# Kernel optimization log

Measured on AMD Instinct MI355X. Metric: run time of the kernel, lower is better.

## Reference

```python
"""Bidirectional hybrid encoder trunk (Hymba-style parallel head groups), DEPTH layers.

Each layer:
  h = RMSNorm(x)
  one combined input projection h @ w_in -> columns partitioned into
    group A: windowed GQA (8 q heads, 2 kv heads, dim 64, +/-128 window, learned per-head sink logit)
    group B: differential attention (4 heads, q/k halves of dim 64, values of dim 128, learned lambda)
  QK-norm (per-head RMSNorm) + rotary (theta 1e4, full head dim) on all q/k
  group outputs concatenated over heads -> one output projection -> residual add
  h = RMSNorm(x); ConvGLU channel mixer: up-proj -> centred depthwise conv (width 3) on gate branch
    -> SiLU(gate) * value -> down-proj -> residual add
Input  x: (BATCH, SEQ, D_MODEL) float32; per-layer parameters stacked on a leading DEPTH axis.
Output:   (BATCH, SEQ, D_MODEL).
"""
import math
import jax, jax.numpy as jnp
from jax import lax
import numpy as np

D_MODEL = 1024
BATCH = 8
SEQ = 2048
DEPTH = 2

HEAD_DIM = 64
SWA_Q_HEADS = 8
SWA_KV_HEADS = 2
WINDOW = 128
BLOCK = 128
DIFF_HEADS = 4
DIFF_QK_DIM = 64
DIFF_V_DIM = 2 * DIFF_QK_DIM
D_FF = ((8 * D_MODEL // 3 + 127) // 128) * 128
CONV_WIDTH = 3
ROPE_THETA = 10000.0
EPS = 1e-6
NEG = -1e30

SWA_Q = SWA_Q_HEADS * HEAD_DIM
SWA_KV = SWA_KV_HEADS * HEAD_DIM
DIFF_Q = DIFF_HEADS * 2 * DIFF_QK_DIM
DIFF_V = DIFF_HEADS * DIFF_V_DIM
IN_COLS = SWA_Q + 2 * SWA_KV + 2 * DIFF_Q + DIFF_V
MIX_WIDTH = SWA_Q + DIFF_V


def rmsnorm(x, g):
    xf = x.astype(jnp.float32)
    y = xf * lax.rsqrt(jnp.mean(xf * xf, axis=-1, keepdims=True) + EPS)
    return (y * g.astype(jnp.float32)).astype(x.dtype)


def rope_tables(seq, dim):
    inv = 1.0 / (ROPE_THETA ** (jnp.arange(0, dim, 2, dtype=jnp.float32) / dim))
    ang = jnp.arange(seq, dtype=jnp.float32)[:, None] * inv[None, :]
    return jnp.cos(ang), jnp.sin(ang)


def apply_rope(x, cos, sin):
    x1, x2 = jnp.split(x.astype(jnp.float32), 2, axis=-1)
    c = cos[None, :, None, :]
    s = sin[None, :, None, :]
    return jnp.concatenate([x1 * c - x2 * s, x2 * c + x1 * s], axis=-1).astype(x.dtype)


def windowed_gqa_sink(q, k, v, sink):
    B, S, Hq, D = q.shape
    Hkv = k.shape[2]
    G = Hq // Hkv
    nb = S // BLOCK
    qb = q.reshape(B, nb, BLOCK, Hkv, G, D)

    def band(t):
        tp = jnp.pad(t, ((0, 0), (BLOCK, BLOCK), (0, 0), (0, 0)))
        tb = tp.reshape(B, nb + 2, BLOCK, Hkv, D)
        return jnp.concatenate([tb[:, :-2], tb[:, 1:-1], tb[:, 2:]], axis=2)

    kb, vb = band(k), band(v)
    scores = jnp.einsum('bnqhgd,bnkhd->bnhgqk', qb, kb,
                        preferred_element_type=jnp.float32) * (D ** -0.5)
    qpos = jnp.arange(nb)[:, None] * BLOCK + jnp.arange(BLOCK)[None, :]
    kpos = (jnp.arange(nb)[:, None] - 1) * BLOCK + jnp.arange(3 * BLOCK)[None, :]
    rel = kpos[:, None, :] - qpos[:, :, None]
    valid = (jnp.abs(rel) <= WINDOW) & (kpos[:, None, :] >= 0) & (kpos[:, None, :] < S)
    scores = jnp.where(valid[None, :, None, None], scores, NEG)
    sink_l = sink.astype(jnp.float32).reshape(Hkv, G)[None, None, :, :, None, None]
    m = jnp.maximum(jnp.max(scores, axis=-1, keepdims=True), sink_l)
    p = jnp.exp(scores - m)
    p = p / (jnp.sum(p, axis=-1, keepdims=True) + jnp.exp(sink_l - m))
    out = jnp.einsum('bnhgqk,bnkhd->bnqhgd', p.astype(v.dtype), vb)
    return out.reshape(B, S, Hq, D)


def diff_attention(q, k, v, lam):
    B, S, H, _, Dk = q.shape
    nb = S // BLOCK
    qb = jnp.moveaxis(q.reshape(B, nb, BLOCK, H, 2, Dk), 1, 0)
    scale = Dk ** -0.5

    def one_block(qi):
        s = jnp.einsum('bqhcd,bkhcd->bhcqk', qi, k,
                       preferred_element_type=jnp.float32) * scale
        p = jax.nn.softmax(s, axis=-1)
        w = p[:, :, 0] - lam * p[:, :, 1]
        return jnp.einsum('bhqk,bkhd->bqhd', w.astype(v.dtype), v)

    out = lax.map(one_block, qb)
    return jnp.moveaxis(out, 0, 1).reshape(B, S, H, v.shape[-1])


def centred_dwconv(x, w, b):
    S = x.shape[1]
    half = CONV_WIDTH // 2
    xp = jnp.pad(x, ((0, 0), (half, half), (0, 0)))
    out = b
    for j in range(CONV_WIDTH):
        out = out + xp[:, j:j + S, :] * w[j]
    return out


def setup_inputs(seed: int = 0) -> dict:
    key = jax.random.key(seed)
    ks = jax.random.split(key, 20)
    f32 = jnp.float32
    nrm = lambda k, shp, sc: jax.random.normal(k, shp, f32) * sc
    L = DEPTH
    return {
        "x": nrm(ks[0], (BATCH, SEQ, D_MODEL), 1.0),
        "g_attn": 1.0 + nrm(ks[1], (L, D_MODEL), 0.02),
        "w_in": nrm(ks[2], (L, D_MODEL, IN_COLS), D_MODEL ** -0.5),
        "qn_a": 1.0 + nrm(ks[3], (L, HEAD_DIM), 0.02),
        "kn_a": 1.0 + nrm(ks[4], (L, HEAD_DIM), 0.02),
        "sink": nrm(ks[5], (L, SWA_Q_HEADS), 0.5),
        "qn_b": 1.0 + nrm(ks[6], (L, DIFF_QK_DIM), 0.02),
        "kn_b": 1.0 + nrm(ks[7], (L, DIFF_QK_DIM), 0.02),
        "lq1": nrm(ks[8], (L, DIFF_QK_DIM), 0.1),
        "lk1": nrm(ks[9], (L, DIFF_QK_DIM), 0.1),
        "lq2": nrm(ks[10], (L, DIFF_QK_DIM), 0.1),
        "lk2": nrm(ks[11], (L, DIFF_QK_DIM), 0.1),
        "subln": 1.0 + nrm(ks[12], (L, DIFF_V_DIM), 0.02),
        "w_out": nrm(ks[13], (L, MIX_WIDTH, D_MODEL), MIX_WIDTH ** -0.5),
        "g_ffn": 1.0 + nrm(ks[14], (L, D_MODEL), 0.02),
        "w_up": nrm(ks[15], (L, D_MODEL, 2 * D_FF), D_MODEL ** -0.5),
        "conv_w": nrm(ks[16], (L, CONV_WIDTH, D_FF), CONV_WIDTH ** -0.5),
        "conv_b": nrm(ks[17], (L, D_FF), 0.02),
        "w_down": nrm(ks[18], (L, D_FF, D_MODEL), D_FF ** -0.5),
    }


def reference(x, g_attn, w_in, qn_a, kn_a, sink, qn_b, kn_b, lq1, lk1, lq2, lk2,
              subln, w_out, g_ffn, w_up, conv_w, conv_b, w_down):
    B, S, _ = x.shape
    cos_a, sin_a = rope_tables(S, HEAD_DIM)
    cos_b, sin_b = rope_tables(S, DIFF_QK_DIM)
    offs = np.cumsum([SWA_Q, SWA_KV, SWA_KV, DIFF_Q, DIFF_Q]).tolist()
    for l in range(DEPTH):
        lambda_init = 0.8 - 0.6 * math.exp(-0.3 * l)
        h = rmsnorm(x, g_attn[l])
        proj = jnp.einsum('bsd,dc->bsc', h, w_in[l])
        qa, ka, va, qb, kb, vb = jnp.split(proj, offs, axis=-1)
        qa = apply_rope(rmsnorm(qa.reshape(B, S, SWA_Q_HEADS, HEAD_DIM), qn_a[l]), cos_a, sin_a)
        ka = apply_rope(rmsnorm(ka.reshape(B, S, SWA_KV_HEADS, HEAD_DIM), kn_a[l]), cos_a, sin_a)
        va = va.reshape(B, S, SWA_KV_HEADS, HEAD_DIM)
        ya = windowed_gqa_sink(qa, ka, va, sink[l])
        qb = apply_rope(rmsnorm(qb.reshape(B, S, 2 * DIFF_HEADS, DIFF_QK_DIM), qn_b[l]), cos_b, sin_b)
        kb = apply_rope(rmsnorm(kb.reshape(B, S, 2 * DIFF_HEADS, DIFF_QK_DIM), kn_b[l]), cos_b, sin_b)
        qb = qb.reshape(B, S, DIFF_HEADS, 2, DIFF_QK_DIM)
        kb = kb.reshape(B, S, DIFF_HEADS, 2, DIFF_QK_DIM)
        vb = vb.reshape(B, S, DIFF_HEADS, DIFF_V_DIM)
        lam = (jnp.exp(jnp.sum(lq1[l].astype(jnp.float32) * lk1[l].astype(jnp.float32)))
               - jnp.exp(jnp.sum(lq2[l].astype(jnp.float32) * lk2[l].astype(jnp.float32)))
               + lambda_init)
        yb = diff_attention(qb, kb, vb, lam)
        yb = rmsnorm(yb, subln[l]) * (1.0 - lambda_init)
        y = jnp.concatenate([ya.reshape(B, S, SWA_Q), yb.reshape(B, S, DIFF_V)], axis=-1)
        x = x + jnp.einsum('bsm,md->bsd', y, w_out[l])
        h = rmsnorm(x, g_ffn[l])
        gate, val = jnp.split(jnp.einsum('bsd,df->bsf', h, w_up[l]), 2, axis=-1)
        gate = centred_dwconv(gate, conv_w[l], conv_b[l])
        x = x + jnp.einsum('bsf,fd->bsd', jax.nn.silu(gate) * val, w_down[l])
    return x
```

## Files before the change

### kernel.hip

```cpp
#include <hip/hip_runtime.h>
#include <hip/hip_cooperative_groups.h>
#include <cstdio>
#include <cstdint>
namespace cg = cooperative_groups;
namespace pg8 {
#define PG8_LAS __attribute__((address_space(3)))
typedef unsigned short bf16_t;
typedef short bf16x8 __attribute__((ext_vector_type(8)));
typedef float f32x4 __attribute__((ext_vector_type(4)));
typedef unsigned u32x4 __attribute__((ext_vector_type(4)));
constexpr int BM = 256, BK = 64, HALF = 128, HTB = HALF * BK * 2  , STAGE_BYTES = 8 * HTB, NXCD = 8, WGM = 8;

__host__ __device__ __forceinline__ int lds_byte(int r, int c) { const int st = (r >> 4) * 2 + (c >> 5), rr = r & 15, cc = c & 31, ob = rr * 64 + cc * 2; return st * 1024 + (ob ^ (((ob >> 9) & 1) << 5)); }
__host__ __device__ __forceinline__ void stage_rc(int b, int& R, int& C) { const int st = b / 1024, sb = b % 1024, swz = sb ^ (((sb >> 9) & 1) << 5); R = (st >> 1) * 16 + swz / 64; C = (st & 1) * 32 + (swz % 64) / 2; }
__host__ __device__ __forceinline__ int perm32(int rho) { const int n = rho >> 4, i = rho & 15; return 8 * (i >> 2) + 4 * n + (i & 3); }

struct Unit { int pm, pn; };
struct Gemm { const bf16_t* A; const bf16_t* Bt; int M, N, K; };

struct StaticOrder {
    int nM, nN, nwg, G, c;
    __host__ __device__ void init(int M, int N, int G_, int c_) { nM = M / BM; nN = N / BM; nwg = nM * nN; G = G_; c = c_; }
    __host__ __device__ bool next(int i, Unit& u) const {
        const long L = (long)i * G + c; if (L >= nwg) return false;
// ... 246 lines not shown
        }
        asm volatile("s_waitcnt lgkmcnt(0)" ::: "memory"); __builtin_amdgcn_s_barrier(); asm volatile("" ::: "memory");
        const int lup = (lane & ~15) | ((fr + 15) & 15), ldn = (lane & ~15) | ((fr + 1) & 15);
        const bool seq_first = (u.pm & 7) == 0, seq_last = (u.pm & 7) == 7;
#pragma unroll
        for (int ai = 0; ai < 2; ++ai) {
            const int chunk = 2 * ai + wr;
#pragma unroll
            for (int n = 0; n < 2; ++n) {
                const int ch = ch0 + 4 * n;
                const f32x4 w0 = *(const f32x4*)(cw + ch), w1 = *(const f32x4*)(cw + FF + ch), w2 = *(const f32x4*)(cw + 2 * FF + ch), bb = *(const f32x4*)(cb + ch);
                const f32x4 above = (chunk > 0) ? *(const LAS f32x4*)(xl + ((chunk - 1) * 2 + 1) * 128 + cl0 + 4 * n) : (f32x4){0.f, 0.f, 0.f, 0.f};
                const f32x4 below = (chunk < 3) ? *(const LAS f32x4*)(xl + ((chunk + 1) * 2 + 0) * 128 + cl0 + 4 * n) : (f32x4){0.f, 0.f, 0.f, 0.f};
                f32x4 Rprev = above, Lcur;
#pragma unroll
                for (int e = 0; e < 4; ++e) Lcur[e] = __shfl(acc[ai][0][0][n][e], ldn);
#pragma unroll
                for (int m = 0; m < 4; ++m) {
                    const int rt = ai * 128 + wr * 64 + m * 16 + fr;
                    const size_t row = (size_t)u.pm * 256 + rt;
                    const f32x4 cur = acc[ai][0][m][n], val = acc[ai][1][m][n];
                    f32x4 Rm, Lnext = below;
#pragma unroll
                    for (int e = 0; e < 4; ++e) { Rm[e] = __shfl(cur[e], lup); if (m < 3) Lnext[e] = __shfl(acc[ai][0][m < 3 ? m + 1 : 3][n][e], ldn); }
                    const f32x4 up = (fr == 0) ? Rprev : Rm, dn = (fr == 15) ? Lnext : Lcur;
                    Rprev = Rm; Lcur = Lnext;
                    const f32x4 pre = bb + w0 * up + w1 * cur + w2 * dn;
                    f32x4 res;
#pragma unroll
                    for (int e = 0; e < 4; ++e) res[e] = silu_f(pre[e]) * val[e];
                    if (rt == 0) {
                        *(f32x4*)(edge + ((size_t)u.pm * 2 + 0) * FF + ch) = cur;
                        if (!seq_first) { float* pp = part + (((size_t)u.pm * 2 + 0) * FF + ch) * 2;
                            *(f32x4*)pp = (f32x4){pre[0], val[0], pre[1], val[1]}; *(f32x4*)(pp + 4) = (f32x4){pre[2], val[2], pre[3], val[3]}; }
                    }
                    if (rt == 255) {
                        *(f32x4*)(edge + ((size_t)u.pm * 2 + 1) * FF + ch) = cur;
                        if (!seq_last) { float* pp = part + (((size_t)u.pm * 2 + 1) * FF + ch) * 2;
                            *(f32x4*)pp = (f32x4){pre[0], val[0], pre[1], val[1]}; *(f32x4*)(pp + 4) = (f32x4){pre[2], val[2], pre[3], val[3]}; }
                    }
                    u32x2 w; w.x = cvt_pk_bf16(res[0], res[1]); w.y = cvt_pk_bf16(res[2], res[3]);
                    *(u32x2*)(ACT + row * FF + ch) = w;
                }
            }
        }
    }
};
namespace att {
typedef __attribute__((ext_vector_type(16))) float f32x16;
typedef __attribute__((ext_vector_type(4))) short s16x4;
typedef short v4i16_t __attribute__((ext_vector_type(4)));
typedef LAS const char* lptr;
__device__ __forceinline__ s16x4 vtr(lptr p) { return __builtin_bit_cast(s16x4, __builtin_amdgcn_ds_read_tr16_b64_v4i16((LAS v4i16_t*)p)); }
__device__ __forceinline__ bf16x8 pack8(const f32x16& s, int b) {
    u32x4 w; w.x = cvt_pk_bf16(s[b], s[b + 1]); w.y = cvt_pk_bf16(s[b + 2], s[b + 3]); w.z = cvt_pk_bf16(s[b + 4], s[b + 5]); w.w = cvt_pk_bf16(s[b + 6], s[b + 7]);
    return __builtin_bit_cast(bf16x8, w);
}
#define MFMA32(a, b, c) __builtin_amdgcn_mfma_f32_32x32x16_bf16((a), (b), (c), 0, 0, 0)

#define LGKM_WAIT(n) asm volatile("s_waitcnt lgkmcnt(" #n ")" ::: "memory")
#define SCHED_FENCE() __builtin_amdgcn_sched_barrier(0)
__device__ __forceinline__ bf16x8 rd128(unsigned addr, int off) { bf16x8 r; asm volatile("ds_read_b128 %0, %1 offset:%c2" : "=&v"(r) : "v"(addr), "i"(off) : "memory"); return r; }
__device__ __forceinline__ s16x4 rdtr(unsigned addr, int off) { s16x4 r; asm volatile("ds_read_b64_tr_b16 %0, %1 offset:%c2" : "=&v"(r) : "v"(addr), "i"(off) : "memory"); return r; }
#define VFRAG(lo, hh) ((bf16x8){lo[0], lo[1], lo[2], lo[3], hh[0], hh[1], hh[2], hh[3]})
constexpr int KROW = 144, VROWD = 320, VROWA = 192;
constexpr int DSTG = 2 * 64 * KROW + 64 * VROWD;
constexpr int ASTG = 64 * KROW + 64 * VROWA;

constexpr int DST3 = 32768;
__device__ __forceinline__ void diff_unit(LAS char* lds, const bf16* __restrict__ QKV, bf16* __restrict__ Y, int b, int h, int qb, float Mb, float lam, const float* __restrict__ subln, float outscale) {
    int tid = threadIdx.x; asm volatile("" : "+v"(tid)); const int lane = tid & 63, w = __builtin_amdgcn_readfirstlane(tid >> 6), q = lane & 31, hi = lane >> 5;
    const int rg = w >> 1, c = w & 1;
    const size_t rowQ = (size_t)b * S + qb * 128 + rg * 32 + q;
    const bf16* qp = QKV + rowQ * NIN + 768 + (2 * h + c) * 64 + hi * 8;
    bf16x8 qf[4];
#pragma unroll
    for (int ds = 0; ds < 4; ++ds) qf[ds] = *(const bf16x8*)(qp + ds * 16);
    const int krow = 8 * w + (lane >> 3), kch = (lane & 7) ^ ((krow >> 1) & 7);
    const int vrow = 4 * w + (lane >> 4), vch = (lane & 15) ^ ((vrow & 3) << 2);
    const bf16* kg = QKV + ((size_t)b * S + krow) * NIN + 1280 + 128 * h + kch * 8;
    const bf16* vg = QKV + ((size_t)b * S + vrow) * NIN + 1792 + 128 * h + vch * 8;
#define DDMA(t, so) do { const size_t o_ = (size_t)(t) * 64 * NIN; LAS unsigned char* d_ = (LAS unsigned char*)lds + (so) + w * 1024; \
        __builtin_amdgcn_global_load_lds((const unsigned*)(kg + o_), (LAS unsigned*)(d_), 16, 0, 0); \
        __builtin_amdgcn_global_load_lds((const unsigned*)(kg + o_ + 64), (LAS unsigned*)(d_ + 8192), 16, 0, 0); \
        __builtin_amdgcn_global_load_lds((const unsigned*)(vg + o_), (LAS unsigned*)(d_ + 16384), 16, 0, 0); \
        __builtin_amdgcn_global_load_lds((const unsigned*)(vg + o_ + 32 * NIN), (LAS unsigned*)(d_ + 16384 + 8192), 16, 0, 0); } while (0)
    f32x16 o[4];
#pragma unroll
    for (int i = 0; i < 4; ++i) o[i] = (f32x16){0.f};
    float l = 0.f;
    constexpr int NT = S / 64;
    DDMA(0, 0); DDMA(1, DST3);
    const unsigned lbase = (unsigned)(size_t)lds;
    unsigned kofs[4], vofs[4];
    { const int sw = (q >> 1) & 7, vq = (lane & 15) >> 2;
#pragma unroll
      for (int ds = 0; ds < 4; ++ds) kofs[ds] = (unsigned)(c * 8192 + q * 128 + (((2 * ds + hi) ^ sw) << 4));
#pragma unroll
      for (int db = 0; db < 4; ++db) vofs[db] = (unsigned)(16384 + (4 * hi + vq) * 256 + ((db ^ vq) << 6) + ((lane >> 4) & 1) * 32 + (lane & 3) * 8); }
    f32x16 negm;
#pragma unroll
    for (int r = 0; r < 16; ++r) negm[r] = -Mb;
    int so_cur = 0, so_nxt2 = 2 * DST3;
    for (int t = 0; t < NT; ++t) {
        asm volatile("s_waitcnt vmcnt(4)" ::: "memory");
        __builtin_amdgcn_s_barrier();
        asm volatile("" ::: "memory");
        { const int tn = (t + 2 < NT) ? t + 2 : NT - 1; DDMA(tn, so_nxt2); }
        const unsigned sb = lbase + so_cur;
        bf16x8 kf[8];
#pragma unroll
        for (int ds = 0; ds < 4; ++ds) { kf[2 * ds] = rd128(sb + kofs[ds], 0); kf[2 * ds + 1] = rd128(sb + kofs[ds], 32 * 128); }
        s16x4 vl[2][4], vh[2][4];
#pragma unroll
        for (int db = 0; db < 4; ++db) { vl[0][db] = rdtr(sb + vofs[db], 0); vh[0][db] = rdtr(sb + vofs[db], 8 * 256); }
        LGKM_WAIT(8); SCHED_FENCE();
        f32x16 s0 = negm, s1 = negm;
#pragma unroll
        for (int ds = 0; ds < 4; ++ds) { s0 = MFMA32(kf[2 * ds], qf[ds], s0); s1 = MFMA32(kf[2 * ds + 1], qf[ds], s1); }
        float ls = 0.f;
#pragma unroll
        for (int r = 0; r < 16; ++r) { s0[r] = __builtin_amdgcn_exp2f(s0[r]); s1[r] = __builtin_amdgcn_exp2f(s1[r]); ls += s0[r] + s1[r]; }
        l += ls;
        bf16x8 pf[4]; pf[0] = pack8(s0, 0); pf[1] = pack8(s0, 8); pf[2] = pack8(s1, 0); pf[3] = pack8(s1, 8);
        SCHED_FENCE();
#pragma unroll
        for (int ks = 0; ks < 4; ++ks) {
            if (ks < 3) {
#pragma unroll
                for (int db = 0; db < 4; ++db) { vl[(ks + 1) & 1][db] = rdtr(sb + vofs[db], (ks + 1) * 16 * 256); vh[(ks + 1) & 1][db] = rdtr(sb + vofs[db], (ks + 1) * 16 * 256 + 8 * 256); }
                LGKM_WAIT(8);
            } else { LGKM_WAIT(0); }
            SCHED_FENCE();
#pragma unroll
            for (int db = 0; db < 4; ++db) o[db] = MFMA32(VFRAG(vl[ks & 1][db], vh[ks & 1][db]), pf[ks], o[db]);
            SCHED_FENCE();
        }
        so_cur = (so_cur == 2 * DST3) ? 0 : so_cur + DST3; so_nxt2 = (so_nxt2 == 2 * DST3) ? 0 : so_nxt2 + DST3;
    }
#undef DDMA
    asm volatile("s_waitcnt vmcnt(0)" ::: "memory");
    __syncthreads();
    l += __shfl_xor(l, 32);
    const float inv = 1.f / l;
    LAS f32x4* xb = (LAS f32x4*)lds + rg * (16 * 64) + lane;
    if (c == 1) {
#pragma unroll
        for (int db = 0; db < 4; ++db)
#pragma unroll
            for (int r4 = 0; r4 < 4; ++r4) xb[(db * 4 + r4) * 64] = (f32x4){o[db][4 * r4], o[db][4 * r4 + 1], o[db][4 * r4 + 2], o[db][4 * r4 + 3]} * inv;
    }
    __syncthreads();
    if (c == 0) {
        float ss = 0.f;
#pragma unroll
        for (int db = 0; db < 4; ++db)
#pragma unroll
            for (int r4 = 0; r4 < 4; ++r4) { const f32x4 ot = xb[(db * 4 + r4) * 64];
#pragma unroll
                for (int e = 0; e < 4; ++e) { const float d = o[db][4 * r4 + e] * inv - lam * ot[e]; o[db][4 * r4 + e] = d; ss += d * d; } }
        ss += __shfl_xor(ss, 32);
        const float rs = rsqrtf(ss * (1.f / 128.f) + EPS) * outscale;
        bf16* yp = Y + rowQ * D + 512 + 128 * h + 4 * hi;
#pragma unroll
        for (int db = 0; db < 4; ++db)
#pragma unroll
            for (int r4 = 0; r4 < 4; ++r4) { const f32x4 gw = *(const f32x4*)(subln + 32 * db + 8 * r4 + 4 * hi);
                u32x2 wv; wv.x = cvt_pk_bf16(o[db][4 * r4] * rs * gw[0], o[db][4 * r4 + 1] * rs * gw[1]); wv.y = cvt_pk_bf16(o[db][4 * r4 + 2] * rs * gw[2], o[db][4 * r4 + 3] * rs * gw[3]);
                *(u32x2*)(yp + 32 * db + 8 * r4) = wv; }
    }
    __syncthreads();
}

__device__ __forceinline__ void swa_unit(LAS char* lds, const bf16* __restrict__ QKV, bf16* __restrict__ Y, int b, int kvh, int n, float Mb, const float* __restrict__ sink) {
    int tid = threadIdx.x; asm volatile("" : "+v"(tid)); const int lane = tid & 63, w = __builtin_amdgcn_readfirstlane(tid >> 6), q = lane & 31, hi = lane >> 5;
    const int head = kvh * 4 + (w >> 1), rb = (w & 1) * 64;
    const size_t rowQ = (size_t)b * S + n * 128 + rb + q;
    bf16x8 qf[2][4];
#pragma unroll
    for (int rg = 0; rg < 2; ++rg)
#pragma unroll
        for (int ds = 0; ds < 4; ++ds) qf[rg][ds] = *(const bf16x8*)(QKV + (rowQ + 32 * rg) * NIN + head * 64 + hi * 8 + ds * 16);
    const int lrow = tid >> 3, lcc = tid & 7;
    const long kp0 = (long)b * S + (long)(n - 1) * 128 + lrow;
    const bf16* kg = QKV + kp0 * NIN + 512 + kvh * 64 + lcc * 8;
    const bf16* vg = QKV + kp0 * NIN + 640 + kvh * 64 + lcc * 8;
    const int kdst = lrow * KROW + lcc * 16, vdst = 64 * KROW + lrow * VROWA + lcc * 16;
    u32x4 st0, st1;
#define ALOAD(t) do { const long o_ = (long)(t) * 64 * NIN; st0 = *(const u32x4*)(kg + o_); st1 = *(const u32x4*)(vg + o_); } while (0)
#define ASTORE(bo) do { *(LAS u32x4*)(lds + (bo) + kdst) = st0; *(LAS u32x4*)(lds + (bo) + vdst) = st1; } while (0)
    f32x16 o[2][2];
// ... 54 lines not shown
        bf16* yp = Y + (rowQ + 32 * rg) * D + head * 64 + 4 * hi;
#pragma unroll
        for (int db = 0; db < 2; ++db)
#pragma unroll
            for (int r4 = 0; r4 < 4; ++r4) { u32x2 wv; wv.x = cvt_pk_bf16(o[rg][db][4 * r4] * inv, o[rg][db][4 * r4 + 1] * inv); wv.y = cvt_pk_bf16(o[rg][db][4 * r4 + 2] * inv, o[rg][db][4 * r4 + 3] * inv);
                *(u32x2*)(yp + 32 * db + 8 * r4) = wv; }
    }
}
}
constexpr size_t MiB = 1u << 20;
constexpr size_t WS_CTL = 0, CTL_BYTES = 65536 + 4 * 65536;
constexpr size_t WS_ROWSQ = 65536;
constexpr int MISC_OFF = 131072 + 4096;
constexpr size_t WS_ROPE = 1 * MiB;
constexpr size_t WS_W = 2 * MiB, W_LAYER = 23 * MiB;
constexpr size_t W_IN = 0, W_OUT = (size_t)NIN * D * 2, W_UP = W_OUT + (size_t)D * D * 2, W_DOWN = W_UP + (size_t)NUP * D * 2;
static_assert(W_DOWN + (size_t)D * FF * 2 <= W_LAYER, "weights");
constexpr size_t WS_H = 48 * MiB;
constexpr size_t WS_QKV = 80 * MiB;
constexpr size_t WS_Y = 152 * MiB;
constexpr size_t WS_ACT = 80 * MiB;
constexpr size_t WS_EDGE = 184 * MiB;
constexpr size_t WS_PART = 186 * MiB;
constexpr size_t WS_END = 190 * MiB;
static_assert(WS_ACT + (size_t)M * FF * 2 <= WS_EDGE && WS_QKV + (size_t)M * NIN * 2 <= WS_Y && WS_Y + (size_t)M * D * 2 <= WS_EDGE, "ws map");

#ifndef REP_P0
#define REP_P0 1
#endif
#ifndef REP_P1
#define REP_P1 1
#endif
#ifndef REP_P3B
#define REP_P3B 1
#endif
#ifndef REP_P4
#define REP_P4 1
#endif
#ifndef ATT_REP
#define ATT_REP 1
#endif
#ifndef REP_P5
#define REP_P5 1
#endif
#ifndef REP_P3
#define REP_P3 1
#endif
#ifndef REP_SYNC
#define REP_SYNC 1
#endif
struct Args {
    const float *x, *g_attn, *w_in, *qn_a, *kn_a, *sink, *qn_b, *kn_b, *lq1, *lk1, *lq2, *lk2, *subln, *w_out, *g_ffn, *w_up, *conv_w, *conv_b, *w_down;
    float* out; unsigned char* ws;
    int rep[8];
};

__device__ __forceinline__ float wave_sum(float v) {
#pragma unroll
    for (int o = 1; o < 64; o <<= 1) v += __shfl_xor(v, o);
    return v;
}
__device__ __forceinline__ float wave_max(float v) {
#pragma unroll
    for (int o = 1; o < 64; o <<= 1) v = fmaxf(v, __shfl_xor(v, o));
    return v;
}
__device__ __forceinline__ unsigned f2bf(float f) { unsigned u = __builtin_bit_cast(unsigned, f); return (u + 0x7fffu + ((u >> 16) & 1u)) >> 16; }
__device__ __forceinline__ unsigned pk2(float lo, float hi) { return f2bf(lo) | (f2bf(hi) << 16); }

__device__ __forceinline__ void transpose_item(const float* __restrict__ W, int K, int N, bf16* __restrict__ WT, LAS float* scr, int kb, int nb, int dnb, int lane, const float* __restrict__ g) {
    const int k0 = 64 * kb, n0 = 32 * nb;
#pragma unroll 8
    for (int i = 0; i < 32; ++i) { const int kk = 2 * i + (lane >> 5); scr[kk * 33 + (lane & 31)] = W[(size_t)(k0 + kk) * N + n0 + (lane & 31)] * (g ? g[k0 + kk] : 1.f); }
    asm volatile("s_waitcnt lgkmcnt(0)" ::: "memory");
    const int c = lane & 7;
#pragma unroll
    for (int j = 0; j < 4; ++j) { const int n = (lane >> 3) + 8 * j; const LAS float* s = scr + (8 * c) * 33 + n;
        u32x4 o; o.x = pk2(s[0 * 33], s[1 * 33]); o.y = pk2(s[2 * 33], s[3 * 33]); o.z = pk2(s[4 * 33], s[5 * 33]); o.w = pk2(s[6 * 33], s[7 * 33]);
        *(u32x4*)(WT + (size_t)(32 * dnb + n) * K + k0 + 8 * c) = o; }
    asm volatile("s_waitcnt lgkmcnt(0)" ::: "memory");
}

__device__ __forceinline__ void convert_rows(const float* __restrict__ x, bf16* __restrict__ out, float* __restrict__ rowsq, int gw, int ngw, int lane) {
    for (int m = gw; m < M; m += ngw) {
        const f32x4* xr = (const f32x4*)(x + (size_t)m * D) + lane; f32x4 v[4]; float s = 0.f;
#pragma unroll
        for (int j = 0; j < 4; ++j) { v[j] = xr[64 * j]; s += dot4(v[j]); }
        s = wave_sum(s);
        if (lane == 0) rowsq[m] = s;
        u32x2* o8 = (u32x2*)(out + (size_t)m * D) + lane;
#pragma unroll
        for (int j = 0; j < 4; ++j) { u32x2 wv; wv.x = pk2(v[j][0], v[j][1]); wv.y = pk2(v[j][2], v[j][3]); o8[64 * j] = wv; }
    }
}

#define XB_TMO      128
#define XB_XCNT(j)  (256  + 64 * (j))
#define XB_XSUB(j)  (1280 + 64 * (j))
#define XB_XGEN(j)  (2304 + 64 * (j))
#define XB_TOP      3328
#define XB_TOPGEN   3392
#define XCD_BAR_WORDS 3456
#define XB_SPIN_CAP (1u << 18)

__device__ __forceinline__ unsigned xb_ld(unsigned* p)              { return __hip_atomic_load(p, __ATOMIC_RELAXED, __HIP_MEMORY_SCOPE_AGENT); }
__device__ __forceinline__ unsigned xb_add(unsigned* p, unsigned v) { return __hip_atomic_fetch_add(p, v, __ATOMIC_RELAXED, __HIP_MEMORY_SCOPE_AGENT); }
__device__ __forceinline__ unsigned xb_xcc_id() { return (unsigned)__builtin_amdgcn_s_getreg((3 << 11) | 20) & 0xFu; }
#define XB_SPIN(cond, bar) do { unsigned _sp = 0; while (cond) { __builtin_amdgcn_s_sleep(1); \
    if ((++_sp & 255u) == 0u) { if (xb_ld(&(bar)[XB_TMO])) break; if (_sp > XB_SPIN_CAP) { atomicAdd(&(bar)[XB_TMO], 1u); break; } } } } while (0)

struct XcdBarrier {
    unsigned* bar; unsigned x;
    volatile LAS unsigned* st;
};
// ... 4 lines not shown
    return b;
}
__device__ __forceinline__ void xcd_barrier_complete(unsigned* bar, unsigned x, unsigned& nloc, unsigned& nx) {
    const unsigned G = gridDim.x * gridDim.y * gridDim.z;
    unsigned sum, cnt, mine, sp = 0u;
    for (;;) {
        sum = 0u; cnt = 0u; mine = 0u;
#pragma unroll
        for (unsigned j = 0; j < 16; ++j) { const unsigned c = xb_ld(&bar[XB_XCNT(j)]); sum += c; cnt += (c > 0u) ? 1u : 0u; mine = (j == x) ? c : mine; }
        if (sum == G) break;
        __builtin_amdgcn_s_sleep(1);
        if ((++sp & 255u) == 0u) { if (xb_ld(&bar[XB_TMO])) break; if (sp > XB_SPIN_CAP) { atomicAdd(&bar[XB_TMO], 1u); break; } }
    }
    nloc = mine > 0u ? mine : 1u; nx = cnt > 0u ? cnt : 1u;
}

__device__ __forceinline__ void xcd_barrier(const XcdBarrier& b) {
    asm volatile("s_waitcnt vmcnt(0)" ::: "memory");
    __syncthreads();
    if (threadIdx.x == 0) {
        unsigned* bar = b.bar;
        __builtin_amdgcn_s_waitcnt(0);
        unsigned nloc = b.st[0], nx = b.st[1];
        if (nloc == 0u) { xcd_barrier_complete(bar, b.x, nloc, nx); b.st[0] = nloc; b.st[1] = nx; }
        const unsigned old = xb_add(&bar[XB_XSUB(b.x)], 1u);
        const unsigned gen = old / nloc;
        if (old + 1u == (gen + 1u) * nloc) {
            __builtin_amdgcn_fence(__ATOMIC_RELEASE, "agent");
            asm volatile("s_waitcnt vmcnt(0)" ::: "memory");
            const unsigned og = xb_add(&bar[XB_TOP], 1u);
            const unsigned tg = og / nx;
            if (og + 1u == (tg + 1u) * nx) xb_add(&bar[XB_TOPGEN], 1u);
            else XB_SPIN(xb_ld(&bar[XB_TOPGEN]) == tg, bar);
            __builtin_amdgcn_fence(__ATOMIC_ACQUIRE, "agent");
            xb_add(&bar[XB_XGEN(b.x)], 1u);
            asm volatile("s_waitcnt vmcnt(0)" ::: "memory");
        } else {
            XB_SPIN(xb_ld(&bar[XB_XGEN(b.x)]) == gen, bar);
            __builtin_amdgcn_fence(__ATOMIC_ACQUIRE, "agent");
            asm volatile("s_waitcnt vmcnt(0)" ::: "memory");
        }
    }
    __syncthreads();
}

__global__ void __launch_bounds__(512, 2) mega_fwd(Args a) {
    extern __shared__ __attribute__((aligned(16))) unsigned char lds_raw[];
    LAS unsigned char* lds = (LAS unsigned char*)lds_raw;
    cg::grid_group grid = cg::this_grid();
    const int tid = threadIdx.x, lane = tid & 63, wave = __builtin_amdgcn_readfirstlane(tid >> 6);
    const int G = gridDim.x, bx = blockIdx.x;
    const int vcu = (G % 8 == 0) ? (bx % 8) * (G / 8) + bx / 8 : bx;
    const int gw = vcu * 8 + wave, ngw = G * 8;
    unsigned char* ws = a.ws;
    float* cosT = (float*)(ws + WS_ROPE); float* sinT = cosT + S * 32;
    bf16* Hb = (bf16*)(ws + WS_H); bf16* QKV = (bf16*)(ws + WS_QKV); bf16* Yb = (bf16*)(ws + WS_Y); bf16* ACT = (bf16*)(ws + WS_ACT);
    float* edge = (float*)(ws + WS_EDGE); float* part = (float*)(ws + WS_PART); float* rowsq = (float*)(ws + WS_ROWSQ);
    volatile LAS unsigned* misc = (volatile LAS unsigned*)(lds + MISC_OFF);
    if (tid < 16) misc[tid] = 0u;
    __syncthreads();
    const XcdBarrier xbar = xcd_barrier_post((unsigned*)(ws + WS_CTL) + 1024, misc);

#define CONVERT_WEIGHTS(L, wv, nwv) do { \
        int lane = threadIdx.x & 63; asm volatile("" : "+v"(lane)); \
        LAS float* scr = (LAS float*)(lds + wave * 16384); \
        constexpr int I_IN = 16 * 72, I_OUT = 16 * 32, I_UP = 16 * 176, I_DOWN = 44 * 32, I_L = I_IN + I_OUT + I_UP + I_DOWN; \
        unsigned char* wl_ = ws + WS_W + (size_t)(L) * W_LAYER; \
        for (int it = (wv); it < I_L; it += (nwv)) { \
            int r = it; \
            if (r < I_IN) { const int kb = r / 72, nb = r % 72; const int pn = nb >> 3, wc = (nb >> 1) & 3, bj = nb & 1; \
                transpose_item(a.w_in + (size_t)(L) * D * NIN, D, NIN, (bf16*)(wl_ + W_IN), scr, kb, nb, 8 * pn + 4 * bj + wc, lane, a.g_attn + (L) * D); continue; } \
            r -= I_IN; \
            if (r < I_OUT) { const int kb = r / 32, nb = r % 32; transpose_item(a.w_out + (size_t)(L) * D * D, D, D, (bf16*)(wl_ + W_OUT), scr, kb, nb, nb, lane, nullptr); continue; } \
            r -= I_OUT; \
            if (r < I_UP) { const int kb = r / 176, nb = r % 176; const int isv = nb >= 88, nn = isv ? nb - 88 : nb; const int dnb = 8 * (nn >> 2) + 4 * isv + (nn & 3); \
                transpose_item(a.w_up + (size_t)(L) * D * NUP, D, NUP, (bf16*)(wl_ + W_UP), scr, kb, nb, dnb, lane, a.g_ffn + (L) * D); continue; } \
            r -= I_UP; \
            { const int kb = r / 32, nb = r % 32; transpose_item(a.w_down + (size_t)(L) * FF * D, FF, D, (bf16*)(wl_ + W_DOWN), scr, kb, nb, nb, lane, nullptr); } \
        } } while (0)
    {
        CONVERT_WEIGHTS(0, gw, ngw);
        for (int i = vcu * 512 + tid; i < S * 32; i += G * 512) {
            const int pos = i >> 5, j = i & 31;
            double inv = 1.0; for (int k = 0; k < j; ++k) inv *= 0.74989420933245582730;
            const double ang = (double)pos * inv;
            const double kq = __builtin_rint(ang * 0.15915494309189533577);
            const double rr = (ang - kq * 6.283185307179586232) - kq * 2.4492935982947064e-16;
            const double r2 = rr * rr;
            double sn = 1.0, cs = 1.0;
#pragma unroll
            for (int k = 12; k >= 1; --k) { sn = 1.0 - sn * r2 / (double)((2 * k) * (2 * k + 1)); cs = 1.0 - cs * r2 / (double)((2 * k - 1) * (2 * k)); }
            cosT[i] = (float)cs; sinT[i] = (float)(sn * rr);
        }
        convert_rows(a.x, Hb, rowsq, gw, ngw, lane);
    }
    asm volatile("s_waitcnt vmcnt(0)" ::: "memory");
    __syncthreads();
    if (tid == 0) { __builtin_amdgcn_fence(__ATOMIC_RELEASE, "agent"); asm volatile("s_waitcnt vmcnt(0)" ::: "memory"); }
    grid.sync();
    if (tid == 0) { __builtin_amdgcn_fence(__ATOMIC_ACQUIRE, "agent"); asm volatile("s_waitcnt vmcnt(0)" ::: "memory"); }
    __syncthreads();

    for (int l = 0; l < DEPTH; ++l) {
        const float lambda_init = 0.8f - 0.6f * __expf(-0.3f * (float)l);
        unsigned char* wl = ws + WS_W + (size_t)l * W_LAYER;
        {
            pg8::Gemm g{Hb, (const bf16*)(wl + W_IN), M, NIN, D}; pg8::StaticOrder So; So.init(M, NIN, G, bx);
            EpiInProj E{QKV, a.qn_a + l * 64, a.kn_a + l * 64, a.qn_b + l * 64, a.kn_b + l * 64, cosT, sinT, rowsq + (size_t)(2 * l) * M};
            for (int rep1 = 0; rep1 < a.rep[1]; ++rep1) pg8::gemm_phase<EpiInProj, pg8::StaticOrder, true, true>(lds, g, So, E);
            if (l == 0 && DEPTH > 1) {
                const int nidle = G - 64;
                if (nidle >= 64) { if (bx >= 64) CONVERT_WEIGHTS(1, (bx - 64) * 8 + wave, nidle * 8); }
                else CONVERT_WEIGHTS(1, gw, ngw);
            }
        }
        xcd_barrier(xbar);
        {
            int lane = threadIdx.x & 63; asm volatile("" : "+v"(lane));
            const float mqa = wave_max(fabsf(a.qn_a[l * 64 + lane])), mka = wave_max(fabsf(a.kn_a[l * 64 + lane]));
            const float mqb = wave_max(fabsf(a.qn_b[l * 64 + lane])), mkb = wave_max(fabsf(a.kn_b[l * 64 + lane]));
            const float MbA = 8.f * mqa * mka * LOG2E * 1.02f, MbB = 8.f * mqb * mkb * LOG2E * 1.02f;
            const float s1 = wave_sum(a.lq1[l * 64 + lane] * a.lk1[l * 64 + lane]), s2 = wave_sum(a.lq2[l * 64 + lane] * a.lk2[l * 64 + lane]);
            const float lam = __expf(s1) - __expf(s2) + lambda_init;
            for (int rep = 0; rep < a.rep[5]; ++rep) {
            for (int uidx = vcu; uidx < NB * 4 * 16; uidx += G) {
                const int bh = uidx >> 4, qb = uidx & 15;
                att::diff_unit((LAS char*)lds, QKV, Yb, bh >> 2, bh & 3, qb, MbB, lam, a.subln + l * 128, 1.f - lambda_init);
            }
            for (int uidx = vcu; uidx < NB * 2 * 16; uidx += G) {
                const int bk = uidx >> 4, n = uidx & 15;
                att::swa_unit((LAS char*)lds, QKV, Yb, bk >> 1, bk & 1, n, MbA, a.sink + l * 8);
            }
            __syncthreads();
            }
        }
        xcd_barrier(xbar);
        {
            pg8::Gemm g{Yb, (const bf16*)(wl + W_OUT), M, D, D}; pg8::StaticOrder So; So.init(M, D, G, bx);
            EpiResid E{Hb, rowsq + (size_t)(2 * l + 1) * M, nullptr};
            pg8::gemm_phase<EpiResid, pg8::StaticOrder, true, true>(lds, g, So, E);
        }
        xcd_barrier(xbar);
        {
            pg8::Gemm g{Hb, (const bf16*)(wl + W_UP), M, NUP, D}; pg8::StaticOrder So; So.init(M, NUP, G, bx);
            EpiUpConv E{ACT, a.conv_w + (size_t)l * 3 * FF, a.conv_b + (size_t)l * FF, edge, part, (LAS float*)(lds + XL_OFF), rowsq + (size_t)(2 * l + 1) * M};
            for (int rep4 = 0; rep4 < a.rep[3]; ++rep4) pg8::gemm_phase<EpiUpConv, pg8::StaticOrder, true, true>(lds, g, So, E);
        }
        xcd_barrier(xbar);
        {
            pg8::Gemm g{ACT, (const bf16*)(wl + W_DOWN), M, D, FF}; pg8::StaticOrder So; So.init(M, D, G, bx);
            { const float* cw = a.conv_w + (size_t)l * 3 * FF; pg8::Unit uu; int tid = threadIdx.x; asm volatile("" : "+v"(tid));
              for (int ui = 0; So.next(ui, uu); ++ui) { const int pm = uu.pm;
                for (int i = tid; i < 2 * FF; i += 512) { const int which = i / FF, ch = i % FF;
                    if (which == 0 && (pm & 7) != 0) { const float* pp = part + (((size_t)pm * 2 + 0) * FF + ch) * 2;
                        const float pre = pp[0] + cw[ch] * edge[((size_t)(pm - 1) * 2 + 1) * FF + ch];
                        ACT[(size_t)(pm * 256) * FF + ch] = (bf16)f2bf(silu_f(pre) * pp[1]); }
                    if (which == 1 && (pm & 7) != 7) { const float* pp = part + (((size_t)pm * 2 + 1) * FF + ch) * 2;
                        const float pre = pp[0] + cw[2 * FF + ch] * edge[((size_t)(pm + 1) * 2 + 0) * FF + ch];
                        ACT[(size_t)(pm * 256 + 255) * FF + ch] = (bf16)f2bf(silu_f(pre) * pp[1]); } } }
              asm volatile("s_waitcnt vmcnt(0)" ::: "memory"); __syncthreads(); }
            const bool lastl = (l + 1 == DEPTH);
            EpiResid E{Hb, lastl ? nullptr : rowsq + (size_t)(2 * l + 2) * M, lastl ? a.out : nullptr};
            pg8::gemm_phase<EpiResid, pg8::StaticOrder, true, true>(lds, g, So, E);
        }
        if (l + 1 < DEPTH) xcd_barrier(xbar);
    }
}

extern "C" void kernel_launch(void* const* d_in, const int* in_sizes, int n_in, void* d_out, int out_size, void* d_ws, size_t ws_size, hipStream_t stream) {
    static int grid = 0;
    if (grid == 0) {
        if (n_in != 19 || ws_size < WS_END) { fprintf(stderr, "kernel_launch: unexpected inputs (n_in %d, ws %zu)\n", n_in, ws_size); grid = -1; return; }
        int dev = 0, cus = 0, per_cu = 0;
        hipGetDevice(&dev);
        hipDeviceGetAttribute(&cus, hipDeviceAttributeMultiprocessorCount, dev);
        hipFuncSetAttribute((const void*)mega_fwd, hipFuncAttributeMaxDynamicSharedMemorySize, LDS_BYTES);
        hipOccupancyMaxActiveBlocksPerMultiprocessor(&per_cu, (const void*)mega_fwd, 512, LDS_BYTES);
        if (per_cu < 1) { fprintf(stderr, "kernel_launch: occupancy query reports %d blocks per CU\n", per_cu); per_cu = 1; }
        grid = cus;
        (void)hipGetLastError();
    }
    if (grid < 0) return;
    if (hipMemsetAsync((char*)d_ws + WS_CTL, 0, CTL_BYTES, stream) != hipSuccess) { fprintf(stderr, "kernel_launch: memset failed\n"); return; }
    Args a{};
    const float** p = (const float**)&a;
    for (int i = 0; i < 19; ++i) p[i] = (const float*)d_in[i];
    a.out = (float*)d_out; a.ws = (unsigned char*)d_ws;
    { const int reps[8] = {REP_P0, REP_P1, REP_P3B, REP_P4, 1, ATT_REP, REP_P3, REP_P5}; for (int i = 0; i < 8; ++i) a.rep[i] = reps[i]; }
    void* args[] = {&a};
    hipError_t e = hipLaunchCooperativeKernel((const void*)mega_fwd, dim3(grid), dim3(512), args, LDS_BYTES, stream);
    if (e != hipSuccess) fprintf(stderr, "cooperative launch failed: %s (grid %d)\n", hipGetErrorString(e), grid);
}
```

Baseline: 1.233 ms.

## Software-pipeline QK^T across tiles in differential attention with 4-stage LDS ring

```diff
diff --git a/kernel.hip b/kernel.hip
--- a/kernel.hip
+++ b/kernel.hip
@@ -322,8 +322,10 @@
 typedef short v4i16_t __attribute__((ext_vector_type(4)));
 typedef LAS const char* lptr;
 __device__ __forceinline__ s16x4 vtr(lptr p) { return __builtin_bit_cast(s16x4, __builtin_amdgcn_ds_read_tr16_b64_v4i16((LAS v4i16_t*)p)); }
+typedef float f32x2_t __attribute__((ext_vector_type(2))); typedef __bf16 bf16x2_t __attribute__((ext_vector_type(2)));
+__device__ __forceinline__ unsigned cvtpk_s(float lo, float hi) { f32x2_t v = {lo, hi}; bf16x2_t b = __builtin_convertvector(v, bf16x2_t); return __builtin_bit_cast(unsigned, b); }
 __device__ __forceinline__ bf16x8 pack8(const f32x16& s, int b) {
-    u32x4 w; w.x = cvt_pk_bf16(s[b], s[b + 1]); w.y = cvt_pk_bf16(s[b + 2], s[b + 3]); w.z = cvt_pk_bf16(s[b + 4], s[b + 5]); w.w = cvt_pk_bf16(s[b + 6], s[b + 7]);
+    u32x4 w; w.x = cvtpk_s(s[b], s[b + 1]); w.y = cvtpk_s(s[b + 2], s[b + 3]); w.z = cvtpk_s(s[b + 4], s[b + 5]); w.w = cvtpk_s(s[b + 6], s[b + 7]);
     return __builtin_bit_cast(bf16x8, w);
 }
 #define MFMA32(a, b, c) __builtin_amdgcn_mfma_f32_32x32x16_bf16((a), (b), (c), 0, 0, 0)
@@ -338,6 +340,7 @@
 constexpr int ASTG = 64 * KROW + 64 * VROWA;
 
 constexpr int DST3 = 32768;
+#define SGB(mask, n) __builtin_amdgcn_sched_group_barrier((mask), (n), 0)
 __device__ __forceinline__ void diff_unit(LAS char* lds, const bf16* __restrict__ QKV, bf16* __restrict__ Y, int b, int h, int qb, float Mb, float lam, const float* __restrict__ subln, float outscale) {
     int tid = threadIdx.x; asm volatile("" : "+v"(tid)); const int lane = tid & 63, w = __builtin_amdgcn_readfirstlane(tid >> 6), q = lane & 31, hi = lane >> 5;
     const int rg = w >> 1, c = w & 1;
@@ -360,7 +363,7 @@
     for (int i = 0; i < 4; ++i) o[i] = (f32x16){0.f};
     float l = 0.f;
     constexpr int NT = S / 64;
-    DDMA(0, 0); DDMA(1, DST3);
+    DDMA(0, 0); DDMA(1, DST3); DDMA(2, 2 * DST3);
     const unsigned lbase = (unsigned)(size_t)lds;
     unsigned kofs[4], vofs[4];
     { const int sw = (q >> 1) & 7, vq = (lane & 15) >> 2;
@@ -371,42 +374,67 @@
     f32x16 negm;
 #pragma unroll
     for (int r = 0; r < 16; ++r) negm[r] = -Mb;
-    int so_cur = 0, so_nxt2 = 2 * DST3;
+    f32x16 s0, s1;
+    { asm volatile("s_waitcnt vmcnt(8)" ::: "memory"); __builtin_amdgcn_s_barrier(); asm volatile("" ::: "memory");
+      bf16x8 kf[8];
+#pragma unroll
+      for (int ds = 0; ds < 4; ++ds) { kf[2 * ds] = rd128(lbase + kofs[ds], 0); kf[2 * ds + 1] = rd128(lbase + kofs[ds], 32 * 128); }
+      LGKM_WAIT(0); SCHED_FENCE();
+      s0 = negm; s1 = negm;
+#pragma unroll
+      for (int ds = 0; ds < 4; ++ds) { s0 = MFMA32(kf[2 * ds], qf[ds], s0); s1 = MFMA32(kf[2 * ds + 1], qf[ds], s1); }
+      SCHED_FENCE(); }
+    int so_cur = 0, so_n1 = DST3, so_n3 = 3 * DST3;
     for (int t = 0; t < NT; ++t) {
         asm volatile("s_waitcnt vmcnt(4)" ::: "memory");
         __builtin_amdgcn_s_barrier();
         asm volatile("" ::: "memory");
-        { const int tn = (t + 2 < NT) ? t + 2 : NT - 1; DDMA(tn, so_nxt2); }
-        const unsigned sb = lbase + so_cur;
+        { const int tn = (t + 3 < NT) ? t + 3 : NT - 1; DDMA(tn, so_n3); }
+        const unsigned sb = lbase + so_cur, sn = lbase + so_n1;
         bf16x8 kf[8];
 #pragma unroll
-        for (int ds = 0; ds < 4; ++ds) { kf[2 * ds] = rd128(sb + kofs[ds], 0); kf[2 * ds + 1] = rd128(sb + kofs[ds], 32 * 128); }
+        for (int ds = 0; ds < 4; ++ds) { kf[2 * ds] = rd128(sn + kofs[ds], 0); kf[2 * ds + 1] = rd128(sn + kofs[ds], 32 * 128); }
         s16x4 vl[2][4], vh[2][4];
 #pragma unroll
         for (int db = 0; db < 4; ++db) { vl[0][db] = rdtr(sb + vofs[db], 0); vh[0][db] = rdtr(sb + vofs[db], 8 * 256); }
-        LGKM_WAIT(8); SCHED_FENCE();
-        f32x16 s0 = negm, s1 = negm;
-#pragma unroll
-        for (int ds = 0; ds < 4; ++ds) { s0 = MFMA32(kf[2 * ds], qf[ds], s0); s1 = MFMA32(kf[2 * ds + 1], qf[ds], s1); }
+        LGKM_WAIT(0); SCHED_FENCE();
+        f32x16 n0 = negm, n1 = negm;
+#pragma unroll
+        for (int ds = 0; ds < 4; ++ds) { n0 = MFMA32(kf[2 * ds], qf[ds], n0); n1 = MFMA32(kf[2 * ds + 1], qf[ds], n1); }
         float ls = 0.f;
 #pragma unroll
-        for (int r = 0; r < 16; ++r) { s0[r] = __builtin_amdgcn_exp2f(s0[r]); s1[r] = __builtin_amdgcn_exp2f(s1[r]); ls += s0[r] + s1[r]; }
+        for (int r = 0; r < 16; ++r) { s0[r] = __builtin_amdgcn_exp2f(s0[r]); ls += s0[r]; }
+        bf16x8 pf[4]; pf[0] = pack8(s0, 0); pf[1] = pack8(s0, 8);
+#pragma unroll
+        for (int i = 0; i < 8; ++i) { SGB(0x008, 1); SGB(0x400, 2); SGB(0x002, 3); }
+        SCHED_FENCE();
+#pragma unroll
+        for (int db = 0; db < 4; ++db) { vl[1][db] = rdtr(sb + vofs[db], 16 * 256); vh[1][db] = rdtr(sb + vofs[db], 16 * 256 + 8 * 256); }
+        s16x4 wl[2][4], wh[2][4];
+#pragma unroll
+        for (int ks = 0; ks < 2; ++ks)
+#pragma unroll
+            for (int db = 0; db < 4; ++db) { wl[ks][db] = rdtr(sb + vofs[db], (ks + 2) * 16 * 256); wh[ks][db] = rdtr(sb + vofs[db], (ks + 2) * 16 * 256 + 8 * 256); }
+        LGKM_WAIT(15); SCHED_FENCE();
+#pragma unroll
+        for (int ks = 0; ks < 2; ++ks)
+#pragma unroll
+            for (int db = 0; db < 4; ++db) o[db] = MFMA32(VFRAG(vl[ks][db], vh[ks][db]), pf[ks], o[db]);
+#pragma unroll
+        for (int r = 0; r < 16; ++r) { s1[r] = __builtin_amdgcn_exp2f(s1[r]); ls += s1[r]; }
         l += ls;
-        bf16x8 pf[4]; pf[0] = pack8(s0, 0); pf[1] = pack8(s0, 8); pf[2] = pack8(s1, 0); pf[3] = pack8(s1, 8);
+        pf[2] = pack8(s1, 0); pf[3] = pack8(s1, 8);
+#pragma unroll
+        for (int i = 0; i < 8; ++i) { SGB(0x008, 1); SGB(0x400, 2); SGB(0x002, 3); }
         SCHED_FENCE();
-#pragma unroll
-        for (int ks = 0; ks < 4; ++ks) {
-            if (ks < 3) {
-#pragma unroll
-                for (int db = 0; db < 4; ++db) { vl[(ks + 1) & 1][db] = rdtr(sb + vofs[db], (ks + 1) * 16 * 256); vh[(ks + 1) & 1][db] = rdtr(sb + vofs[db], (ks + 1) * 16 * 256 + 8 * 256); }
-                LGKM_WAIT(8);
-            } else { LGKM_WAIT(0); }
-            SCHED_FENCE();
-#pragma unroll
-            for (int db = 0; db < 4; ++db) o[db] = MFMA32(VFRAG(vl[ks & 1][db], vh[ks & 1][db]), pf[ks], o[db]);
-            SCHED_FENCE();
-        }
-        so_cur = (so_cur == 2 * DST3) ? 0 : so_cur + DST3; so_nxt2 = (so_nxt2 == 2 * DST3) ? 0 : so_nxt2 + DST3;
+        LGKM_WAIT(0); SCHED_FENCE();
+#pragma unroll
+        for (int ks = 0; ks < 2; ++ks)
+#pragma unroll
+            for (int db = 0; db < 4; ++db) o[db] = MFMA32(VFRAG(wl[ks][db], wh[ks][db]), pf[2 + ks], o[db]);
+        SCHED_FENCE();
+        s0 = n0; s1 = n1;
+        so_cur = so_n1; so_n1 = (so_n1 == 3 * DST3) ? 0 : so_n1 + DST3; so_n3 = (so_n3 == 3 * DST3) ? 0 : so_n3 + DST3;
     }
 #undef DDMA
     asm volatile("s_waitcnt vmcnt(0)" ::: "memory");
@@ -567,7 +595,6 @@
 struct Args {
     const float *x, *g_attn, *w_in, *qn_a, *kn_a, *sink, *qn_b, *kn_b, *lq1, *lk1, *lq2, *lk2, *subln, *w_out, *g_ffn, *w_up, *conv_w, *conv_b, *w_down;
     float* out; unsigned char* ws;
-    int rep[8];
 };
 
 __device__ __forceinline__ float wave_sum(float v) {
@@ -575,6 +602,7 @@
     for (int o = 1; o < 64; o <<= 1) v += __shfl_xor(v, o);
     return v;
 }
+__device__ __forceinline__ float uniform_f(float v) { return __uint_as_float(__builtin_amdgcn_readfirstlane(__float_as_uint(v))); }
 __device__ __forceinline__ float wave_max(float v) {
 #pragma unroll
     for (int o = 1; o < 64; o <<= 1) v = fmaxf(v, __shfl_xor(v, o));
@@ -685,14 +713,17 @@
     const int G = gridDim.x, bx = blockIdx.x;
     const int vcu = (G % 8 == 0) ? (bx % 8) * (G / 8) + bx / 8 : bx;
     const int gw = vcu * 8 + wave, ngw = G * 8;
-    unsigned char* ws = a.ws;
-    float* cosT = (float*)(ws + WS_ROPE); float* sinT = cosT + S * 32;
-    bf16* Hb = (bf16*)(ws + WS_H); bf16* QKV = (bf16*)(ws + WS_QKV); bf16* Yb = (bf16*)(ws + WS_Y); bf16* ACT = (bf16*)(ws + WS_ACT);
-    float* edge = (float*)(ws + WS_EDGE); float* part = (float*)(ws + WS_PART); float* rowsq = (float*)(ws + WS_ROWSQ);
+    typedef const __attribute__((address_space(4))) Args* kargs_t;
+    const kargs_t kap = (kargs_t)__builtin_amdgcn_kernarg_segment_ptr();
+#define PHASE_ARGS() kargs_t ap = kap; asm volatile("" : "+s"(ap)); unsigned char* const ws = ap->ws; \
+    float* const cosT = (float*)(ws + WS_ROPE); float* const sinT = cosT + S * 32; \
+    bf16* const Hb = (bf16*)(ws + WS_H); bf16* const QKV = (bf16*)(ws + WS_QKV); bf16* const Yb = (bf16*)(ws + WS_Y); bf16* const ACT = (bf16*)(ws + WS_ACT); \
+    float* const edge = (float*)(ws + WS_EDGE); float* const part = (float*)(ws + WS_PART); float* const rowsq = (float*)(ws + WS_ROWSQ); \
+    (void)cosT; (void)sinT; (void)Hb; (void)QKV; (void)Yb; (void)ACT; (void)edge; (void)part; (void)rowsq
     volatile LAS unsigned* misc = (volatile LAS unsigned*)(lds + MISC_OFF);
     if (tid < 16) misc[tid] = 0u;
     __syncthreads();
-    const XcdBarrier xbar = xcd_barrier_post((unsigned*)(ws + WS_CTL) + 1024, misc);
+    XcdBarrier xbar; { PHASE_ARGS(); xbar = xcd_barrier_post((unsigned*)(ws + WS_CTL) + 1024, misc); }
 
 #define CONVERT_WEIGHTS(L, wv, nwv) do { \
         int lane = threadIdx.x & 63; asm volatile("" : "+v"(lane)); \
@@ -702,16 +733,17 @@
         for (int it = (wv); it < I_L; it += (nwv)) { \
             int r = it; \
             if (r < I_IN) { const int kb = r / 72, nb = r % 72; const int pn = nb >> 3, wc = (nb >> 1) & 3, bj = nb & 1; \
-                transpose_item(a.w_in + (size_t)(L) * D * NIN, D, NIN, (bf16*)(wl_ + W_IN), scr, kb, nb, 8 * pn + 4 * bj + wc, lane, a.g_attn + (L) * D); continue; } \
+                transpose_item(ap->w_in + (size_t)(L) * D * NIN, D, NIN, (bf16*)(wl_ + W_IN), scr, kb, nb, 8 * pn + 4 * bj + wc, lane, ap->g_attn + (L) * D); continue; } \
             r -= I_IN; \
-            if (r < I_OUT) { const int kb = r / 32, nb = r % 32; transpose_item(a.w_out + (size_t)(L) * D * D, D, D, (bf16*)(wl_ + W_OUT), scr, kb, nb, nb, lane, nullptr); continue; } \
+            if (r < I_OUT) { const int kb = r / 32, nb = r % 32; transpose_item(ap->w_out + (size_t)(L) * D * D, D, D, (bf16*)(wl_ + W_OUT), scr, kb, nb, nb, lane, nullptr); continue; } \
             r -= I_OUT; \
             if (r < I_UP) { const int kb = r / 176, nb = r % 176; const int isv = nb >= 88, nn = isv ? nb - 88 : nb; const int dnb = 8 * (nn >> 2) + 4 * isv + (nn & 3); \
-                transpose_item(a.w_up + (size_t)(L) * D * NUP, D, NUP, (bf16*)(wl_ + W_UP), scr, kb, nb, dnb, lane, a.g_ffn + (L) * D); continue; } \
+                transpose_item(ap->w_up + (size_t)(L) * D * NUP, D, NUP, (bf16*)(wl_ + W_UP), scr, kb, nb, dnb, lane, ap->g_ffn + (L) * D); continue; } \
             r -= I_UP; \
-            { const int kb = r / 32, nb = r % 32; transpose_item(a.w_down + (size_t)(L) * FF * D, FF, D, (bf16*)(wl_ + W_DOWN), scr, kb, nb, nb, lane, nullptr); } \
+            { const int kb = r / 32, nb = r % 32; transpose_item(ap->w_down + (size_t)(L) * FF * D, FF, D, (bf16*)(wl_ + W_DOWN), scr, kb, nb, nb, lane, nullptr); } \
         } } while (0)
     {
+        PHASE_ARGS();
         CONVERT_WEIGHTS(0, gw, ngw);
         for (int i = vcu * 512 + tid; i < S * 32; i += G * 512) {
             const int pos = i >> 5, j = i & 31;
@@ -725,7 +757,7 @@
             for (int k = 12; k >= 1; --k) { sn = 1.0 - sn * r2 / (double)((2 * k) * (2 * k + 1)); cs = 1.0 - cs * r2 / (double)((2 * k - 1) * (2 * k)); }
             cosT[i] = (float)cs; sinT[i] = (float)(sn * rr);
         }
-        convert_rows(a.x, Hb, rowsq, gw, ngw, lane);
+        convert_rows(ap->x, Hb, rowsq, gw, ngw, lane);
     }
     asm volatile("s_waitcnt vmcnt(0)" ::: "memory");
     __syncthreads();
@@ -736,11 +768,11 @@
 
     for (int l = 0; l < DEPTH; ++l) {
         const float lambda_init = 0.8f - 0.6f * __expf(-0.3f * (float)l);
-        unsigned char* wl = ws + WS_W + (size_t)l * W_LAYER;
         {
+            PHASE_ARGS(); unsigned char* const wl = ws + WS_W + (size_t)l * W_LAYER; (void)wl;
             pg8::Gemm g{Hb, (const bf16*)(wl + W_IN), M, NIN, D}; pg8::StaticOrder So; So.init(M, NIN, G, bx);
-            EpiInProj E{QKV, a.qn_a + l * 64, a.kn_a + l * 64, a.qn_b + l * 64, a.kn_b + l * 64, cosT, sinT, rowsq + (size_t)(2 * l) * M};
-            for (int rep1 = 0; rep1 < a.rep[1]; ++rep1) pg8::gemm_phase<EpiInProj, pg8::StaticOrder, true, true>(lds, g, So, E);
+            EpiInProj E{QKV, ap->qn_a + l * 64, ap->kn_a + l * 64, ap->qn_b + l * 64, ap->kn_b + l * 64, cosT, sinT, rowsq + (size_t)(2 * l) * M};
+            pg8::gemm_phase<EpiInProj, pg8::StaticOrder, true, true>(lds, g, So, E);
             if (l == 0 && DEPTH > 1) {
                 const int nidle = G - 64;
                 if (nidle >= 64) { if (bx >= 64) CONVERT_WEIGHTS(1, (bx - 64) * 8 + wave, nidle * 8); }
@@ -749,40 +781,44 @@
         }
         xcd_barrier(xbar);
         {
+            PHASE_ARGS(); unsigned char* const wl = ws + WS_W + (size_t)l * W_LAYER; (void)wl;
             int lane = threadIdx.x & 63; asm volatile("" : "+v"(lane));
-            const float mqa = wave_max(fabsf(a.qn_a[l * 64 + lane])), mka = wave_max(fabsf(a.kn_a[l * 64 + lane]));
-            const float mqb = wave_max(fabsf(a.qn_b[l * 64 + lane])), mkb = wave_max(fabsf(a.kn_b[l * 64 + lane]));
-            const float MbA = 8.f * mqa * mka * LOG2E * 1.02f, MbB = 8.f * mqb * mkb * LOG2E * 1.02f;
-            const float s1 = wave_sum(a.lq1[l * 64 + lane] * a.lk1[l * 64 + lane]), s2 = wave_sum(a.lq2[l * 64 + lane] * a.lk2[l * 64 + lane]);
-            const float lam = __expf(s1) - __expf(s2) + lambda_init;
-            for (int rep = 0; rep < a.rep[5]; ++rep) {
+            const float mqa = wave_max(fabsf(ap->qn_a[l * 64 + lane])), mka = wave_max(fabsf(ap->kn_a[l * 64 + lane]));
+            const float mqb = wave_max(fabsf(ap->qn_b[l * 64 + lane])), mkb = wave_max(fabsf(ap->kn_b[l * 64 + lane]));
+            const float MbA = uniform_f(8.f * mqa * mka * LOG2E * 1.02f), MbB = uniform_f(8.f * mqb * mkb * LOG2E * 1.02f);
+            const float s1 = wave_sum(ap->lq1[l * 64 + lane] * ap->lk1[l * 64 + lane]), s2 = wave_sum(ap->lq2[l * 64 + lane] * ap->lk2[l * 64 + lane]);
+            const float lam = uniform_f(__expf(s1) - __expf(s2) + lambda_init);
+            {
             for (int uidx = vcu; uidx < NB * 4 * 16; uidx += G) {
                 const int bh = uidx >> 4, qb = uidx & 15;
-                att::diff_unit((LAS char*)lds, QKV, Yb, bh >> 2, bh & 3, qb, MbB, lam, a.subln + l * 128, 1.f - lambda_init);
+                att::diff_unit((LAS char*)lds, QKV, Yb, bh >> 2, bh & 3, qb, MbB, lam, ap->subln + l * 128, 1.f - lambda_init);
             }
             for (int uidx = vcu; uidx < NB * 2 * 16; uidx += G) {
                 const int bk = uidx >> 4, n = uidx & 15;
-                att::swa_unit((LAS char*)lds, QKV, Yb, bk >> 1, bk & 1, n, MbA, a.sink + l * 8);
+                att::swa_unit((LAS char*)lds, QKV, Yb, bk >> 1, bk & 1, n, MbA, ap->sink + l * 8);
             }
             __syncthreads();
             }
         }
         xcd_barrier(xbar);
         {
+            PHASE_ARGS(); unsigned char* const wl = ws + WS_W + (size_t)l * W_LAYER; (void)wl;
             pg8::Gemm g{Yb, (const bf16*)(wl + W_OUT), M, D, D}; pg8::StaticOrder So; So.init(M, D, G, bx);
             EpiResid E{Hb, rowsq + (size_t)(2 * l + 1) * M, nullptr};
             pg8::gemm_phase<EpiResid, pg8::StaticOrder, true, true>(lds, g, So, E);
         }
         xcd_barrier(xbar);
         {
+            PHASE_ARGS(); unsigned char* const wl = ws + WS_W + (size_t)l * W_LAYER; (void)wl;
             pg8::Gemm g{Hb, (const bf16*)(wl + W_UP), M, NUP, D}; pg8::StaticOrder So; So.init(M, NUP, G, bx);
-            EpiUpConv E{ACT, a.conv_w + (size_t)l * 3 * FF, a.conv_b + (size_t)l * FF, edge, part, (LAS float*)(lds + XL_OFF), rowsq + (size_t)(2 * l + 1) * M};
-            for (int rep4 = 0; rep4 < a.rep[3]; ++rep4) pg8::gemm_phase<EpiUpConv, pg8::StaticOrder, true, true>(lds, g, So, E);
+            EpiUpConv E{ACT, ap->conv_w + (size_t)l * 3 * FF, ap->conv_b + (size_t)l * FF, edge, part, (LAS float*)(lds + XL_OFF), rowsq + (size_t)(2 * l + 1) * M};
+            pg8::gemm_phase<EpiUpConv, pg8::StaticOrder, true, true>(lds, g, So, E);
         }
         xcd_barrier(xbar);
         {
+            PHASE_ARGS(); unsigned char* const wl = ws + WS_W + (size_t)l * W_LAYER; (void)wl;
             pg8::Gemm g{ACT, (const bf16*)(wl + W_DOWN), M, D, FF}; pg8::StaticOrder So; So.init(M, D, G, bx);
-            { const float* cw = a.conv_w + (size_t)l * 3 * FF; pg8::Unit uu; int tid = threadIdx.x; asm volatile("" : "+v"(tid));
+            { const float* cw = ap->conv_w + (size_t)l * 3 * FF; pg8::Unit uu; int tid = threadIdx.x; asm volatile("" : "+v"(tid));
               for (int ui = 0; So.next(ui, uu); ++ui) { const int pm = uu.pm;
                 for (int i = tid; i < 2 * FF; i += 512) { const int which = i / FF, ch = i % FF;
                     if (which == 0 && (pm & 7) != 0) { const float* pp = part + (((size_t)pm * 2 + 0) * FF + ch) * 2;
@@ -793,7 +829,7 @@
                         ACT[(size_t)(pm * 256 + 255) * FF + ch] = (bf16)f2bf(silu_f(pre) * pp[1]); } } }
               asm volatile("s_waitcnt vmcnt(0)" ::: "memory"); __syncthreads(); }
             const bool lastl = (l + 1 == DEPTH);
-            EpiResid E{Hb, lastl ? nullptr : rowsq + (size_t)(2 * l + 2) * M, lastl ? a.out : nullptr};
+            EpiResid E{Hb, lastl ? nullptr : rowsq + (size_t)(2 * l + 2) * M, lastl ? ap->out : nullptr};
             pg8::gemm_phase<EpiResid, pg8::StaticOrder, true, true>(lds, g, So, E);
         }
         if (l + 1 < DEPTH) xcd_barrier(xbar);
@@ -819,7 +855,6 @@
     const float** p = (const float**)&a;
     for (int i = 0; i < 19; ++i) p[i] = (const float*)d_in[i];
     a.out = (float*)d_out; a.ws = (unsigned char*)d_ws;
-    { const int reps[8] = {REP_P0, REP_P1, REP_P3B, REP_P4, 1, ATT_REP, REP_P3, REP_P5}; for (int i = 0; i < 8; ++i) a.rep[i] = reps[i]; }
     void* args[] = {&a};
     hipError_t e = hipLaunchCooperativeKernel((const void*)mega_fwd, dim3(grid), dim3(512), args, LDS_BYTES, stream);
     if (e != hipSuccess) fprintf(stderr, "cooperative launch failed: %s (grid %d)\n", hipGetErrorString(e), grid);
```

Result: no change. 1.223 ms (-0.8%).
